# Kernel tuning notes

Hardware: AMD Instinct MI355X
Metric: run time of the kernel (lower is better)

Reference implementation:

```python
import math
import jax
import jax.numpy as jnp
from jax import lax

D_MODEL = 1024
BATCH = 4
SEQ = 8192
DEPTH = 4

GRID_W = 64
CTX_LEN = 256
HEAD_DIM = 64
A_HEADS = 4
A_KV_HEADS = 2
A_WIDTH = A_HEADS * HEAD_DIM
A_KV_WIDTH = A_KV_HEADS * HEAD_DIM
HY_WIDTH = 256
HY_ORDER = 2
HY_IN = (HY_ORDER + 1) * HY_WIDTH
HY_BANDS = 16
HY_EMB_DIM = 1 + 2 * HY_BANDS
HY_HIDDEN = 64
HY_FILTER_CH = 2 * HY_ORDER * HY_WIDTH
HY_FAST_DECAY = 0.3
HY_SLOW_DECAY = 1.5
HY_TARGET = 1e-2
D_HEADS = 4
D_VALUE_DIM = 2 * HEAD_DIM
D_WIDTH = D_HEADS * D_VALUE_DIM
D_QK_WIDTH = D_HEADS * 2 * HEAD_DIM
MIX_WIDTH = A_WIDTH + HY_WIDTH + D_WIDTH
IN_SPLITS = (A_WIDTH, A_WIDTH + A_KV_WIDTH, A_WIDTH + 2 * A_KV_WIDTH, A_WIDTH + 2 * A_KV_WIDTH + HY_IN, A_WIDTH + 2 * A_KV_WIDTH + HY_IN + D_QK_WIDTH, A_WIDTH + 2 * A_KV_WIDTH + HY_IN + 2 * D_QK_WIDTH)
IN_WIDTH = A_WIDTH + 2 * A_KV_WIDTH + HY_IN + 2 * D_QK_WIDTH + D_WIDTH
D_FF = 2816
ROPE_THETA = 10000.0
Q_BLOCK = 128
EPS = 1e-6


def rms_norm(x, g):
    xf = x.astype(jnp.float32)
    y = xf * lax.rsqrt(jnp.mean(xf * xf, axis=-1, keepdims=True) + EPS)
    return (y * g.astype(jnp.float32)).astype(x.dtype)


def modulate(h, shift, scale):
    return h * (1.0 + scale) + shift


def dwconv3(u, w, b):
    up = jnp.pad(u, ((0, 0), (1, 1), (0, 0)))
    return up[:, :-2] * w[0] + up[:, 1:-1] * w[1] + up[:, 2:] * w[2] + b


def axial_rope_tables(rows, cols):
    n_freq = HEAD_DIM // 4
    inv = ROPE_THETA ** (-jnp.arange(n_freq, dtype=jnp.float32) / n_freq)
    ang = jnp.concatenate([rows[:, None] * inv, cols[:, None] * inv], axis=-1)
    return jnp.cos(ang), jnp.sin(ang)


def apply_rope(x, cos, sin):
    t = x.shape[1]
    bshape = (t,) + (1,) * (x.ndim - 3) + (cos.shape[-1],)
    c = cos.reshape(bshape)
    s = sin.reshape(bshape)
    xf = x.astype(jnp.float32)
    x1 = xf[..., 0::2]
    x2 = xf[..., 1::2]
    out = jnp.stack([x1 * c - x2 * s, x1 * s + x2 * c], axis=-1).reshape(x.shape)
    return out.astype(x.dtype)


def sweep_attention(q, k, v):
    b, hk, g, n, d = q.shape
    nb = n // Q_BLOCK
    qb = jnp.moveaxis(q.reshape(b, hk, g, nb, Q_BLOCK, d), 3, 0)
    scale = d ** -0.5

    def one_block(qi):
        s = jnp.einsum('bkgqd,bksd->bkgqs', qi, k, preferred_element_type=jnp.float32) * scale
        p = jax.nn.softmax(s, axis=-1)
        return jnp.einsum('bkgqs,bksd->bkgqd', p.astype(v.dtype), v)

    o = lax.map(one_block, qb)
    return jnp.moveaxis(o, 0, 3).reshape(b, hk, g, n, v.shape[-1])


def gqa_attention(q, k, v):
    b, n, h, d = q.shape
    hk = k.shape[2]
    qg = q.reshape(b, n, hk, h // hk, d).transpose(0, 2, 3, 1, 4)
    o = sweep_attention(qg, k.transpose(0, 2, 1, 3), v.transpose(0, 2, 1, 3))
    return o.transpose(0, 3, 1, 2, 4).reshape(b, n, h * v.shape[-1])


def diff_attention(q, k, v, lam):
    vv = v.transpose(0, 2, 1, 3)

    def component(j):
        qj = q[..., j, :].transpose(0, 2, 1, 3)[:, :, None]
        kj = k[..., j, :].transpose(0, 2, 1, 3)
        return sweep_attention(qj, kj, vv)[:, :, 0]

    o = component(0) - lam.astype(v.dtype) * component(1)
    return o.transpose(0, 2, 1, 3)


def hyena_filters(n, fw1, fb1, fw2, fb2, fw3, fb3, freq):
    pos = jnp.arange(n, dtype=jnp.float32)
    t = (pos / max(n - 1, 1))[:, None]
    w = 2.0 * math.pi * pos[:, None] / n
    bands = jnp.linspace(1e-4, HY_BANDS - 1, HY_BANDS, dtype=jnp.float32)
    z = jnp.concatenate([t, jnp.cos(bands * w), -jnp.sin(bands * w)], axis=-1)
    h = jnp.sin(freq * (z.astype(fw1.dtype) @ fw1 + fb1))
    h = jnp.sin(freq * (h @ fw2 + fb2))
    h = (h @ fw3 + fb3).astype(jnp.float32)
    max_decay = math.log(HY_TARGET) / HY_FAST_DECAY
    min_decay = math.log(HY_TARGET) / HY_SLOW_DECAY
    deltas = jnp.linspace(min_decay, max_decay, HY_WIDTH, dtype=jnp.float32)
    decay = jnp.exp(-t * jnp.abs(deltas))
    h = h.reshape(n, 2, HY_ORDER, HY_WIDTH) * decay[:, None, None, :]
    return h / (jnp.sum(jnp.abs(h), axis=(0, 1), keepdims=True) + EPS)


def long_conv(u, h_fwd, h_bwd, bias):
    n = u.shape[1]
    k = jnp.concatenate([h_fwd, jnp.zeros_like(h_fwd[:1]), h_bwd[:0:-1]], axis=0)
    k_f = jnp.fft.rfft(k, n=2 * n, axis=0)
    u32 = u.astype(jnp.float32)
    y = jnp.fft.irfft(jnp.fft.rfft(u32, n=2 * n, axis=1) * k_f[None], n=2 * n, axis=1)[:, :n]
    return (y + u32 * bias.astype(jnp.float32)).astype(u.dtype)


def hyena(u, conv_w, conv_b, fw1, fb1, fw2, fb2, fw3, fb3, freq, bias):
    n = u.shape[1]
    u = dwconv3(u, conv_w, conv_b)
    v, x1, x2 = jnp.split(u, 3, axis=-1)
    h = hyena_filters(n, fw1, fb1, fw2, fb2, fw3, fb3, freq)
    z = x1 * long_conv(v, h[:, 0, 0], h[:, 1, 0], bias[0])
    return x2 * long_conv(z, h[:, 0, 1], h[:, 1, 1], bias[1])


def merge_groups(ya, yh, yd, g_out, w_out, lam_init):
    b, n = ya.shape[:2]
    ya = rms_norm(ya, g_out[:A_WIDTH])
    yh = rms_norm(yh, g_out[A_WIDTH:A_WIDTH + HY_WIDTH])
    yd = rms_norm(yd, g_out[A_WIDTH + HY_WIDTH:].reshape(D_HEADS, D_VALUE_DIM)) * (1.0 - lam_init)
    return jnp.concatenate([ya, yh, yd.reshape(b, n, D_WIDTH)], axis=-1) @ w_out


def token_mixers(h, hc, cos, sin, lam, lam_init, need_ctx, w_in, qn_a, kn_a, qn_d, kn_d, hy_conv_w, hy_conv_b, hy_fw1, hy_fb1, hy_fw2, hy_fb2, hy_fw3, hy_fb3, hy_freq, hy_bias, g_out, w_out):
    b, n = h.shape[:2]
    m = hc.shape[1]
    qa, ka, va, hy, qd, kd, vd = jnp.split(h @ w_in, IN_SPLITS, axis=-1)
    qa_c, ka_c, va_c, hy_c, qd_c, kd_c, vd_c = jnp.split(hc @ w_in, IN_SPLITS, axis=-1)
    ka = apply_rope(rms_norm(ka.reshape(b, n, A_KV_HEADS, HEAD_DIM), kn_a), cos, sin)
    va = va.reshape(b, n, A_KV_HEADS, HEAD_DIM)
    ka_c = rms_norm(ka_c.reshape(b, m, A_KV_HEADS, HEAD_DIM), kn_a)
    va_c = va_c.reshape(b, m, A_KV_HEADS, HEAD_DIM)
    qa = apply_rope(rms_norm(qa.reshape(b, n, A_HEADS, HEAD_DIM), qn_a), cos, sin)
    ya = gqa_attention(qa, jnp.concatenate([ka_c, ka], axis=1), jnp.concatenate([va_c, va], axis=1))
    kd = apply_rope(rms_norm(kd.reshape(b, n, D_HEADS, 2, HEAD_DIM), kn_d), cos, sin)
    vd = vd.reshape(b, n, D_HEADS, D_VALUE_DIM)
    kd_c = rms_norm(kd_c.reshape(b, m, D_HEADS, 2, HEAD_DIM), kn_d)
    vd_c = vd_c.reshape(b, m, D_HEADS, D_VALUE_DIM)
    qd = apply_rope(rms_norm(qd.reshape(b, n, D_HEADS, 2, HEAD_DIM), qn_d), cos, sin)
    yd = diff_attention(qd, jnp.concatenate([kd_c, kd], axis=1), jnp.concatenate([vd_c, vd], axis=1), lam)
    yh = hyena(hy, hy_conv_w, hy_conv_b, hy_fw1, hy_fb1, hy_fw2, hy_fb2, hy_fw3, hy_fb3, hy_freq, hy_bias)
    y = merge_groups(ya, yh, yd, g_out, w_out, lam_init)
    if not need_ctx:
        return y, None
    qa_c = rms_norm(qa_c.reshape(b, m, A_HEADS, HEAD_DIM), qn_a)
    ya_c = gqa_attention(qa_c, ka_c, va_c)
    qd_c = rms_norm(qd_c.reshape(b, m, D_HEADS, 2, HEAD_DIM), qn_d)
    yd_c = diff_attention(qd_c, kd_c, vd_c, lam)
    yh_c = hyena(hy_c, hy_conv_w, hy_conv_b, hy_fw1, hy_fb1, hy_fw2, hy_fb2, hy_fw3, hy_fb3, hy_freq, hy_bias)
    return y, merge_groups(ya_c, yh_c, yd_c, g_out, w_out, lam_init)


def conv_glu(h, w_up, conv_w, conv_b, w_down):
    a, v = jnp.split(h @ w_up, 2, axis=-1)
    a = dwconv3(a, conv_w, conv_b)
    return (jax.nn.gelu(a, approximate=True) * v) @ w_down


def setup_inputs(seed: int = 0) -> dict:
    key = jax.random.key(seed)
    keys = iter(jax.random.split(key, 40))

    def nrm(shape, scale):
        return jax.random.normal(next(keys), shape, jnp.float32) * scale

    def gain(shape):
        return 1.0 + nrm(shape, 0.02)

    L = DEPTH
    return {
        'x': nrm((BATCH, SEQ, D_MODEL), 1.0),
        'c': nrm((BATCH, D_MODEL), 1.0),
        'ctx': nrm((BATCH, CTX_LEN, D_MODEL), 1.0),
        'c_ctx': nrm((D_MODEL,), 1.0),
        'norm1_g': gain((L, D_MODEL)),
        'norm2_g': gain((L, D_MODEL)),
        'w_mod': nrm((L, D_MODEL, 6 * D_MODEL), 0.5 * D_MODEL ** -0.5),
        'b_mod': nrm((L, 6 * D_MODEL), 0.02),
        'w_in': nrm((L, D_MODEL, IN_WIDTH), D_MODEL ** -0.5),
        'qn_a': gain((L, HEAD_DIM)),
        'kn_a': gain((L, HEAD_DIM)),
        'qn_d': gain((L, HEAD_DIM)),
        'kn_d': gain((L, HEAD_DIM)),
        'lam_q1': nrm((L, HEAD_DIM), 0.1),
        'lam_k1': nrm((L, HEAD_DIM), 0.1),
        'lam_q2': nrm((L, HEAD_DIM), 0.1),
        'lam_k2': nrm((L, HEAD_DIM), 0.1),
        'hy_conv_w': nrm((L, 3, HY_IN), 3 ** -0.5),
        'hy_conv_b': nrm((L, HY_IN), 0.02),
        'hy_fw1': nrm((L, HY_EMB_DIM, HY_HIDDEN), HY_EMB_DIM ** -0.5),
        'hy_fb1': nrm((L, HY_HIDDEN), 0.5),
        'hy_fw2': nrm((L, HY_HIDDEN, HY_HIDDEN), HY_HIDDEN ** -0.5),
        'hy_fb2': nrm((L, HY_HIDDEN), 0.5),
        'hy_fw3': nrm((L, HY_HIDDEN, HY_FILTER_CH), HY_HIDDEN ** -0.5),
        'hy_fb3': nrm((L, HY_FILTER_CH), 0.02),
        'hy_freq': gain((L, HY_HIDDEN)),
        'hy_bias': nrm((L, HY_ORDER, HY_WIDTH), 0.1),
        'g_out': gain((L, MIX_WIDTH)),
        'w_out': nrm((L, MIX_WIDTH, D_MODEL), MIX_WIDTH ** -0.5),
        'w_up': nrm((L, D_MODEL, 2 * D_FF), D_MODEL ** -0.5),
        'ffn_conv_w': nrm((L, 3, D_FF), 3 ** -0.5),
        'ffn_conv_b': nrm((L, D_FF), 0.02),
        'w_down': nrm((L, D_FF, D_MODEL), D_FF ** -0.5),
    }


def reference(x, c, ctx, c_ctx, norm1_g, norm2_g, w_mod, b_mod, w_in, qn_a, kn_a, qn_d, kn_d, lam_q1, lam_k1, lam_q2, lam_k2, hy_conv_w, hy_conv_b, hy_fw1, hy_fb1, hy_fw2, hy_fb2, hy_fw3, hy_fb3, hy_freq, hy_bias, g_out, w_out, w_up, ffn_conv_w, ffn_conv_b, w_down):
    n_tok = x.shape[1]
    n_rows = n_tok // GRID_W
    rows = jnp.repeat(jnp.arange(n_rows, dtype=jnp.float32), GRID_W)
    cols = jnp.tile(jnp.arange(GRID_W, dtype=jnp.float32), n_rows)
    cos, sin = axial_rope_tables(rows, cols)
# ... rest of the reference not shown
```

## Files before the change

### kernel.hip

```cpp
#include <hip/hip_runtime.h>
#include <cstdio>
#include <cstdint>
__device__ __forceinline__ int lane_id_v() { int l; asm volatile("v_mbcnt_lo_u32_b32 %0, -1, 0\n\tv_mbcnt_hi_u32_b32 %0, -1, %0" : "=v"(l)); return l; }
namespace pg8 {
#define PG8_LAS __attribute__((address_space(3)))
typedef unsigned short bf16_t;
typedef short bf16x8 __attribute__((ext_vector_type(8)));
typedef float f32x4 __attribute__((ext_vector_type(4)));
typedef unsigned u32x4 __attribute__((ext_vector_type(4)));
constexpr int BM = 256, BK = 64, HALF = 128, HTB = HALF * BK * 2  , STAGE_BYTES = 8 * HTB, NXCD = 8, WGM = 8;

__host__ __device__ __forceinline__ int lds_byte(int r, int c) { const int st = (r >> 4) * 2 + (c >> 5), rr = r & 15, cc = c & 31, ob = rr * 64 + cc * 2; return st * 1024 + (ob ^ (((ob >> 9) & 1) << 5)); }
__host__ __device__ __forceinline__ void stage_rc(int b, int& R, int& C) { const int st = b / 1024, sb = b % 1024, swz = sb ^ (((sb >> 9) & 1) << 5); R = (st >> 1) * 16 + swz / 64; C = (st & 1) * 32 + (swz % 64) / 2; }
__host__ __device__ __forceinline__ int perm32(int rho) { const int n = rho >> 4, i = rho & 15; return 8 * (i >> 2) + 4 * n + (i & 3); }

struct Unit { int pm, pn; };
struct Gemm { const bf16_t* A; const bf16_t* Bt; int M, N, K; };

struct StaticOrder {
    int nM, nN, nwg, G, c;
    __host__ __device__ void init(int M, int N, int G_, int c_) { nM = M / BM; nN = N / BM; nwg = nM * nN; G = G_; c = c_; }
    __host__ __device__ bool next(int i, Unit& u) const {
        const long L = (long)i * G + c; if (L >= nwg) return false;
        int wgid = (int)L; { const int q = nwg / NXCD, r = nwg % NXCD, xcd = wgid % NXCD, off = wgid / NXCD; wgid = (xcd < r ? xcd * (q + 1) : r * (q + 1) + (xcd - r) * q) + off; }
// ... 517 lines not shown
#ifndef PROBE_PLAIN_LAUNCH
#define PROBE_PLAIN_LAUNCH 0
#endif
#ifndef EXTRA_SYNC
#define EXTRA_SYNC 0
#endif

__device__ __forceinline__ unsigned f2bf(float f) { unsigned u = __builtin_bit_cast(unsigned, f); return (u + 0x7fffu + ((u >> 16) & 1u)) >> 16; }
__device__ __forceinline__ unsigned pk2(float lo, float hi) { return f2bf(lo) | (f2bf(hi) << 16); }
__device__ __forceinline__ float bf2f(bf16_t u) { return __uint_as_float((unsigned)u << 16); }
__device__ __forceinline__ float bflo(unsigned w) { return __uint_as_float(w << 16); }
__device__ __forceinline__ float bfhi(unsigned w) { return __uint_as_float(w & 0xffff0000u); }
__device__ __forceinline__ float shx(float v, int m, int lane) { return __builtin_bit_cast(float, __builtin_amdgcn_ds_bpermute((lane ^ m) << 2, __builtin_bit_cast(int, v))); }
__device__ __forceinline__ float wave_sum(float v) {
    const int lane = lane_id_v();
#pragma unroll
    for (int o = 1; o < 64; o <<= 1) v += shx(v, o, lane);
    return v;
}
__device__ __forceinline__ float block_sum(float v, LAS float* RED, int tid) {
    v = wave_sum(v); __syncthreads(); if ((tid & 63) == 0) RED[tid >> 6] = v; __syncthreads();
    float s = 0.f;
#pragma unroll
    for (int w = 0; w < 8; ++w) s += RED[w];
    return s;
}

struct EpiGateRes {
    static constexpr bool PERM = false, AFTER_DRAIN = false;
    const float* base_lat; float* out_lat; const float* base_ctx; float* out_ctx; const float* gate; int row_off;
    __device__ __forceinline__ void operator()(const pg8::f32x4 (&acc)[2][2][4][2], const pg8::Unit& u, int wr, int wc, int fr, int fq) const {
        const int col0 = u.pn * 256 + wc * 32 + 4 * fq;
#pragma unroll
        for (int ai = 0; ai < 2; ++ai)
#pragma unroll
            for (int m = 0; m < 4; ++m) {
                const int r = row_off + u.pm * 256 + ai * 128 + wr * 64 + m * 16 + fr;
                const bool lat = r < ML; const int bi = lat ? (r >> 13) : 4;
                const size_t off = lat ? (size_t)r * 1024 : (size_t)(r - ML) * 1024;
                const float* bp = (lat ? base_lat : base_ctx) + off + col0; float* op = (lat ? out_lat : out_ctx) + off + col0;
                const float* gp = gate + bi * 6144 + col0;
#pragma unroll
                for (int bj = 0; bj < 2; ++bj)
#pragma unroll
                    for (int n = 0; n < 2; ++n) {
                        const pg8::f32x4 g4 = *(const pg8::f32x4*)(gp + bj * 128 + n * 16), b4 = *(const pg8::f32x4*)(bp + bj * 128 + n * 16);
                        *(pg8::f32x4*)(op + bj * 128 + n * 16) = b4 + g4 * acc[ai][bj][m][n];
                    }
            }
    }
};

__device__ __forceinline__ float dpp_ror1(float v) { return __builtin_bit_cast(float, __builtin_amdgcn_update_dpp(0, __builtin_bit_cast(int, v), 0x121, 0xF, 0xF, false)); }
__device__ __forceinline__ float dpp_rol1(float v) { return __builtin_bit_cast(float, __builtin_amdgcn_update_dpp(0, __builtin_bit_cast(int, v), 0x12F, 0xF, 0xF, false)); }
struct EpiGlu {
    static constexpr bool PERM = true, AFTER_DRAIN = false;
    bf16_t* G; const float* cw; const float* cb; int nrows;
    __device__ __forceinline__ void operator()(const pg8::f32x4 (&acc)[2][2][4][2], const pg8::Unit& u, int wr, int wc, int fr, int fq) const {
        const int ch0 = u.pn * 128 + wc * 32 + 8 * fq;
        float w0[8], w1[8], w2[8], bb[8];
#pragma unroll
        for (int hq = 0; hq < 2; ++hq) { const pg8::f32x4 q0 = *(const pg8::f32x4*)(cw + ch0 + 4 * hq), q1 = *(const pg8::f32x4*)(cw + DFF + ch0 + 4 * hq), q2 = *(const pg8::f32x4*)(cw + 2 * DFF + ch0 + 4 * hq), q3 = *(const pg8::f32x4*)(cb + ch0 + 4 * hq);
#pragma unroll
            for (int e = 0; e < 4; ++e) { w0[4 * hq + e] = q0[e]; w1[4 * hq + e] = q1[e]; w2[4 * hq + e] = q2[e]; bb[4 * hq + e] = q3[e]; } }
#pragma unroll
        for (int ai = 0; ai < 2; ++ai) {
            const int kb = u.pm * 4 + ai * 2 + wr;
#pragma unroll
            for (int m = 0; m < 4; ++m) {
                const int rl = 16 * m + fr, gr = 62 * kb - 1 + rl;
                bool first, last; if (gr < ML) { const int t = gr & 8191; first = t == 0; last = t == 8191; } else { const int t = (gr - ML) & 255; first = t == 0; last = t == 255; }
                float res[8];
#pragma unroll
                for (int n = 0; n < 2; ++n)
#pragma unroll
                    for (int e = 0; e < 4; ++e) {
                        const float x0 = acc[ai][0][m][n][e];
                        const float ru = dpp_ror1(x0), rd = dpp_rol1(x0);
                        const float rum = dpp_ror1(acc[ai][0][m > 0 ? m - 1 : 0][n][e]), rdp = dpp_rol1(acc[ai][0][m < 3 ? m + 1 : 3][n][e]);
                        float xu = fr == 0 ? rum : ru, xd = fr == 15 ? rdp : rd;
                        xu = first ? 0.f : xu; xd = last ? 0.f : xd;
                        const int c = 4 * n + e;
                        const float x = w0[c] * xu + w1[c] * x0 + w2[c] * xd + bb[c];
                        const float uu = 0.7978845608028654f * (x + 0.044715f * x * x * x);
                        const float th = 1.0f - 2.0f / (1.0f + __expf(2.0f * uu));
                        res[c] = 0.5f * x * (1.0f + th) * acc[ai][1][m][n][e];
                    }
                if (rl >= 1 && rl <= 62 && gr < nrows) { v4u o; o.x = pk2(res[0], res[1]); o.y = pk2(res[2], res[3]); o.z = pk2(res[4], res[5]); o.w = pk2(res[6], res[7]);
                    *(v4u*)(G + (size_t)gr * DFF + ch0) = o; }
            }
        }
    }
};

struct EpiInProj {
    static constexpr bool PERM = true, AFTER_DRAIN = false;
    bf16_t *qa, *ka, *va, *qd, *kd, *vd, *hyr, *hyrc; const float *qn_a, *kn_a, *qn_d, *kn_d; const cf* rope;
    __device__ __forceinline__ void operator()(const pg8::f32x4 (&acc)[2][2][4][2], const pg8::Unit& u, int wr, int wc, int fr, int fq) const {
        const int pn = u.pn, lane = fr + 16 * fq;
        bool normed, keyrow; const float* gain = qn_a; float scale = 1.f; bf16_t* dbase; int dpitch, dcol, nh = 1, hidx = 0;
        if (pn == 0) { normed = true; gain = qn_a; scale = attn_body::C2; dbase = qa; dpitch = 256; keyrow = false; dcol = wc * 64; }
        else if (pn == 1) { keyrow = true; dpitch = 64; nh = 2; dcol = 0; if (wc < 2) { normed = true; gain = kn_a; dbase = ka; hidx = wc; } else { normed = false; dbase = va; hidx = wc - 2; } }
        else if (pn < 5) { normed = false; dbase = hyr; dpitch = 0; keyrow = false; dcol = (pn - 2) * 256 + wc * 64; }
        else if (pn < 7) { normed = true; gain = qn_d; scale = attn_body::C2; dbase = qd; dpitch = 512; keyrow = false; dcol = ((pn - 5) * 4 + wc) * 64; }
        else if (pn < 9) { normed = true; gain = kn_d; dbase = kd; dpitch = 64; keyrow = true; nh = 8; hidx = (pn - 7) * 4 + wc; dcol = 0; }
        else { normed = false; dbase = vd; dpitch = 128; keyrow = true; nh = 4; hidx = (pn - 9) * 2 + (wc >> 1); dcol = (wc & 1) * 64; }
        pg8::f32x4 gg[2][2];
#pragma unroll
        for (int bj = 0; bj < 2; ++bj)
#pragma unroll
            for (int n = 0; n < 2; ++n) gg[bj][n] = *(const pg8::f32x4*)(gain + 32 * bj + 8 * fq + 4 * n);
#pragma unroll
        for (int ai = 0; ai < 2; ++ai)
#pragma unroll
            for (int m = 0; m < 4; ++m) {
                const int r = u.pm * 256 + ai * 128 + wr * 64 + m * 16 + fr;
                const bool lat = r < ML; int b, t; if (lat) { b = r >> 13; t = r & 8191; } else { b = (r - ML) >> 8; t = (r - ML) & 255; }
                const size_t drow = keyrow ? (size_t)(b * nh + hidx) * NKEY + (lat ? 256 + t : t) : (size_t)r;
                if (pn >= 2 && pn < 5) {
                    bf16_t* cbp = lat ? hyr + (size_t)b * 768 * 8192 + t : hyrc + (size_t)b * 768 * 256 + t; const size_t cst = lat ? 8192 : 256;
#pragma unroll
                    for (int bj = 0; bj < 2; ++bj)
#pragma unroll
                        for (int n = 0; n < 2; ++n)
#pragma unroll
                            for (int e = 0; e < 4; ++e) cbp[(size_t)(dcol + 32 * bj + 8 * fq + 4 * n + e) * cst] = (bf16_t)f2bf(acc[ai][bj][m][n][e]);
                    continue;
                }
                bf16_t* dp = dbase + drow * dpitch + dcol + 8 * fq;
                float rinv = 1.f;
                if (normed) { float ss = 0.f;
#pragma unroll
                    for (int bj = 0; bj < 2; ++bj)
#pragma unroll
                        for (int n = 0; n < 2; ++n) { const pg8::f32x4 x = acc[ai][bj][m][n]; ss += (x[0] * x[0] + x[1] * x[1]) + (x[2] * x[2] + x[3] * x[3]); }
                    ss += shx(ss, 16, lane); ss += shx(ss, 32, lane);
                    rinv = scale / sqrtf(ss * (1.0f / 64.0f) + EPSF); }
#pragma unroll
                for (int bj = 0; bj < 2; ++bj) {
                    pg8::f32x4 y0 = acc[ai][bj][m][0], y1 = acc[ai][bj][m][1];
                    if (normed) {
                        y0 = y0 * rinv * gg[bj][0]; y1 = y1 * rinv * gg[bj][1];
                        if (lat) { const int p = bj == 0 ? (t >> 6) : (t & 63); const pg8::f32x4* rp = (const pg8::f32x4*)(rope + p * 16 + 4 * fq); const pg8::f32x4 c01 = rp[0], c23 = rp[1];
                            const pg8::f32x4 z0 = {y0[0] * c01[0] - y0[1] * c01[1], y0[0] * c01[1] + y0[1] * c01[0], y0[2] * c01[2] - y0[3] * c01[3], y0[2] * c01[3] + y0[3] * c01[2]};
                            const pg8::f32x4 z1 = {y1[0] * c23[0] - y1[1] * c23[1], y1[0] * c23[1] + y1[1] * c23[0], y1[2] * c23[2] - y1[3] * c23[3], y1[2] * c23[3] + y1[3] * c23[2]};
                            y0 = z0; y1 = z1; }
                    }
                    v4u o; o.x = pk2(y0[0], y0[1]); o.y = pk2(y0[2], y0[3]); o.z = pk2(y1[0], y1[1]); o.w = pk2(y1[2], y1[3]);
                    *(v4u*)(dp + 32 * bj) = o;
                }
            }
    }
};

template <int PERM_UP = 0> __device__ __forceinline__ void transpose_item(const float* W, int K, int N, bf16_t* WT, LAS float* scr, int item, int lane) {
    const int nblk = N / 32, kb = item / nblk, nb = item % nblk, k0 = 64 * kb, n0 = 32 * nb;
#pragma unroll 8
    for (int i = 0; i < 32; ++i) { const int kk = 2 * i + (lane >> 5); scr[kk * 33 + (lane & 31)] = W[(size_t)(k0 + kk) * N + n0 + (lane & 31)]; }
    asm volatile("s_waitcnt lgkmcnt(0)" ::: "memory");
    const int c = lane & 7;
#pragma unroll
    for (int j = 0; j < 4; ++j) { const int n = (lane >> 3) + 8 * j; const LAS float* s = scr + (8 * c) * 33 + n;
        v4u o; o.x = pk2(s[0 * 33], s[1 * 33]); o.y = pk2(s[2 * 33], s[3 * 33]); o.z = pk2(s[4 * 33], s[5 * 33]); o.w = pk2(s[6 * 33], s[7 * 33]);
        int row = n0 + n; if (PERM_UP == 2) { const int nl = row & 255; row = (row & ~255) + 128 * ((nl >> 5) & 1) + 32 * (nl >> 6) + (nl & 31); }
        if (PERM_UP == 1) { const bool isv = row >= DFF; const int ch = isv ? row - DFF : row; row = (ch >> 7) * 256 + (isv ? 128 : 0) + (ch & 127); }
        *(v4u*)(WT + (size_t)row * K + k0 + 8 * c) = o; }
    asm volatile("s_waitcnt lgkmcnt(0)" ::: "memory");
}

__device__ __forceinline__ void norm_mod(const float* xl, const float* xc, const float* g, const float* mod, int shoff, int scoff, bf16_t* H, int nrows, int gw, int NGW, int lane, int rbeg = 0) {
    for (int r = rbeg + gw; r < nrows; r += 4 * NGW) {
        int rr[4]; const float* xp[4]; const float* mp[4];
#pragma unroll
        for (int k = 0; k < 4; ++k) { const int rk = r + k * NGW; rr[k] = rk < nrows ? rk : r; xp[k] = rr[k] < ML ? xl + (size_t)rr[k] * 1024 : xc + (size_t)(rr[k] - ML) * 1024; mp[k] = mod + (rr[k] < ML ? (rr[k] >> 13) : 4) * 6144; }
        f32x4 v[4][4]; float ss[4];
#pragma unroll
        for (int k = 0; k < 4; ++k)
#pragma unroll
            for (int j = 0; j < 4; ++j) v[k][j] = ((const f32x4*)xp[k])[lane + 64 * j];
#pragma unroll
        for (int k = 0; k < 4; ++k) { ss[k] = 0.f;
#pragma unroll
            for (int j = 0; j < 4; ++j) ss[k] += (v[k][j].x * v[k][j].x + v[k][j].y * v[k][j].y) + (v[k][j].z * v[k][j].z + v[k][j].w * v[k][j].w); }
#pragma unroll
        for (int o = 1; o < 64; o <<= 1) {
#pragma unroll
            for (int k = 0; k < 4; ++k) ss[k] += shx(ss[k], o, lane); }
#pragma unroll
        for (int j = 0; j < 4; ++j) { const int col = 4 * lane + 256 * j;
            const f32x4 g4 = *(const f32x4*)(g + col);
#pragma unroll
            for (int k = 0; k < 4; ++k) { if (k == 0 || r + k * NGW < nrows) {
                const float rinv = 1.0f / sqrtf(ss[k] * (1.0f / 1024.0f) + EPSF);
                const f32x4 sc4 = *(const f32x4*)(mp[k] + scoff + col), sh4 = *(const f32x4*)(mp[k] + shoff + col); const f32x4 o = (v[k][j] * rinv * g4) * (sc4 + 1.0f) + sh4;
                v2u w; w.x = pk2(o.x, o.y); w.y = pk2(o.z, o.w); *(v2u*)(H + (size_t)rr[k] * 1024 + col) = w; } }
        }
    }
}

struct DualOrder {
    pg8::StaticOrder base; int mode, c, pm0, nN, nextra;
    __device__ __forceinline__ bool next(int i, pg8::Unit& u) const {
        if (mode == 0) return base.next(i, u);
        if (i > 0 || c >= nextra) return false;
        u.pm = pm0 + c / nN; u.pn = c % nN; return true; }
    __device__ __forceinline__ void a_ready(const pg8::Unit&) const {}
    __device__ __forceinline__ void done(const pg8::Unit&) const {}
};

__device__ __forceinline__ cf mk2(float x, float y) { cf r; r.x = x; r.y = y; return r; }
__device__ __forceinline__ cf cmul(cf a, cf b) { return mk2(a.x * b.x - a.y * b.y, a.x * b.y + a.y * b.x); }
__device__ __forceinline__ cf cmulc(cf a, cf b) { return mk2(a.x * b.x + a.y * b.y, a.y * b.x - a.x * b.y); }
__device__ __forceinline__ cf ld_f2_l2(const cf* p) {
    const unsigned long long w = __hip_atomic_load((const unsigned long long*)p, __ATOMIC_RELAXED, __HIP_MEMORY_SCOPE_AGENT);
    return mk2(__uint_as_float((unsigned)w), __uint_as_float((unsigned)(w >> 32)));
}
__device__ __forceinline__ int PX(int i) { return i + (i >> 6); }
__device__ __forceinline__ cf twid(float frac) { return mk2(__builtin_amdgcn_cosf(frac), -__builtin_amdgcn_sinf(frac)); }
__device__ __forceinline__ void bfly4_fwd(cf& a0, cf& a1, cf& a2, cf& a3) {
    const cf s02 = a0 + a2, d02 = a0 - a2, s13 = a1 + a3, d13 = a1 - a3;
    a0 = s02 + s13; a2 = s02 - s13; a1 = mk2(d02.x + d13.y, d02.y - d13.x); a3 = mk2(d02.x - d13.y, d02.y + d13.x);
}
__device__ __forceinline__ void bfly4_inv(cf& a0, cf& a1, cf& a2, cf& a3) {
    const cf s02 = a0 + a2, d02 = a0 - a2, s13 = a1 + a3, d13 = a1 - a3;
    a0 = s02 + s13; a2 = s02 - s13; a1 = mk2(d02.x - d13.y, d02.y + d13.x); a3 = mk2(d02.x + d13.y, d02.y - d13.x);
}
template <int LG, bool INV> __device__ __forceinline__ void fft_pass2(LAS cf* X, int tid) {
    constexpr int L = 1 << LG, L16 = L >> 4, L4 = L >> 2; constexpr float fL = 1.0f / (float)L;
#pragma unroll 1
    for (int i = 0; i < 2; ++i) {
        const int it = tid + 512 * i; int g, j;
        if (LG == 14) { g = 0; j = it; } else if (LG == 10) { j = it & 63; g = it >> 6; } else { g = it & 255; j = it >> 8; }
        const int base = g * L + j;
        cf e[4][4];
#pragma unroll
        for (int r = 0; r < 4; ++r)
#pragma unroll
            for (int m = 0; m < 4; ++m) e[r][m] = X[PX(base + r * L16 + m * L4)];
        const cf v1 = twid((float)(4 * j) * fL), v2 = cmul(v1, v1), v3 = cmul(v2, v1);
        if (!INV) {
#pragma unroll
            for (int r = 0; r < 4; ++r) { bfly4_fwd(e[r][0], e[r][1], e[r][2], e[r][3]);
                const cf w1 = twid((float)(j + r * L16) * fL), w2 = cmul(w1, w1), w3 = cmul(w2, w1);
                e[r][1] = cmul(e[r][1], w1); e[r][2] = cmul(e[r][2], w2); e[r][3] = cmul(e[r][3], w3); }
#pragma unroll
            for (int p = 0; p < 4; ++p) { bfly4_fwd(e[0][p], e[1][p], e[2][p], e[3][p]); e[1][p] = cmul(e[1][p], v1); e[2][p] = cmul(e[2][p], v2); e[3][p] = cmul(e[3][p], v3); }
        } else {
#pragma unroll
            for (int p = 0; p < 4; ++p) { e[1][p] = cmulc(e[1][p], v1); e[2][p] = cmulc(e[2][p], v2); e[3][p] = cmulc(e[3][p], v3); bfly4_inv(e[0][p], e[1][p], e[2][p], e[3][p]); }
#pragma unroll
            for (int r = 0; r < 4; ++r) { const cf w1 = twid((float)(j + r * L16) * fL), w2 = cmul(w1, w1), w3 = cmul(w2, w1);
                e[r][1] = cmulc(e[r][1], w1); e[r][2] = cmulc(e[r][2], w2); e[r][3] = cmulc(e[r][3], w3); bfly4_inv(e[r][0], e[r][1], e[r][2], e[r][3]); }
        }
#pragma unroll
        for (int r = 0; r < 4; ++r)
#pragma unroll
            for (int m = 0; m < 4; ++m) X[PX(base + r * L16 + m * L4)] = e[r][m];
    }
    __syncthreads();
}
__device__ __forceinline__ void fft_last_fwd(LAS cf* X, int tid, cf* KFW, float bias, float scale) {
#pragma unroll 2
    for (int i = 0; i < 8; ++i) { const int it = tid + 512 * i, g = it & 255, k = it >> 8, base = g * 64 + 4 * k;
        cf e0 = X[PX(base)], e1 = X[PX(base + 1)], e2 = X[PX(base + 2)], e3 = X[PX(base + 3)];
        bfly4_fwd(e0, e1, e2, e3);
        if (KFW) { cf* o = KFW + (4 * k) * 256 + g; o[0] = mk2((e0.x + bias) * scale, e0.y * scale); o[256] = mk2((e1.x + bias) * scale, e1.y * scale); o[512] = mk2((e2.x + bias) * scale, e2.y * scale); o[768] = mk2((e3.x + bias) * scale, e3.y * scale); }
        else { X[PX(base)] = e0; X[PX(base + 1)] = e1; X[PX(base + 2)] = e2; X[PX(base + 3)] = e3; } }
    __syncthreads();
}
__device__ __forceinline__ void fft_first_inv_mul(LAS cf* X, int tid, const cf* KFR) {
#pragma unroll 2
    for (int i = 0; i < 8; ++i) { const int it = tid + 512 * i, g = it & 255, k = it >> 8, base = g * 64 + 4 * k; const cf* q = KFR + (4 * k) * 256 + g;
        cf e0 = cmul(X[PX(base)], ld_f2_l2(q)), e1 = cmul(X[PX(base + 1)], ld_f2_l2(q + 256)), e2 = cmul(X[PX(base + 2)], ld_f2_l2(q + 512)), e3 = cmul(X[PX(base + 3)], ld_f2_l2(q + 768));
        bfly4_inv(e0, e1, e2, e3);
        X[PX(base)] = e0; X[PX(base + 1)] = e1; X[PX(base + 2)] = e2; X[PX(base + 3)] = e3; }
    __syncthreads();
}
__device__ __forceinline__ void fft_mid_mul(LAS cf* X, int tid, const cf* KFR) {
#pragma unroll 2
    for (int i = 0; i < 8; ++i) { const int it = tid + 512 * i, g = it & 255, k = it >> 8, base = g * 64 + 4 * k; const cf* q = KFR + (4 * k) * 256 + g;
        cf e0 = X[PX(base)], e1 = X[PX(base + 1)], e2 = X[PX(base + 2)], e3 = X[PX(base + 3)];
        const cf k0 = ld_f2_l2(q), k1 = ld_f2_l2(q + 256), k2 = ld_f2_l2(q + 512), k3 = ld_f2_l2(q + 768);
        bfly4_fwd(e0, e1, e2, e3);
        e0 = cmul(e0, k0); e1 = cmul(e1, k1); e2 = cmul(e2, k2); e3 = cmul(e3, k3);
        bfly4_inv(e0, e1, e2, e3);
        X[PX(base)] = e0; X[PX(base + 1)] = e1; X[PX(base + 2)] = e2; X[PX(base + 3)] = e3; }
    __syncthreads();
}
__device__ __forceinline__ void fft_fwd_lds(LAS cf* X, int tid) { fft_pass2<14, false>(X, tid); fft_pass2<10, false>(X, tid); fft_pass2<6, false>(X, tid); }
__device__ __forceinline__ void fft_inv_lds(LAS cf* X, int tid) { fft_pass2<6, true>(X, tid); fft_pass2<10, true>(X, tid); fft_pass2<14, true>(X, tid); }
__device__ __forceinline__ void conv8(const bf16_t* p, int c, int n, float w0, float w1, float w2, float b, float (&o)[8]) {
// ... 146 lines not shown
            H2[i] = sinf(FB[128 + j] * s); }
        __syncthreads();
#pragma unroll 1
        for (int half = 0; half < 2; ++half) { const int q = tid + 512 * half, c = q & 255;
            float w[64];
#pragma unroll
            for (int e = 0; e < 64; ++e) w[e] = fw3[(size_t)e * 1024 + q];
            const float b3 = fb3[q], adelta = 3.0701134573253945f + (float)c * ((15.350567286626973f - 3.0701134573253945f) / 255.0f);
#pragma unroll 1
            for (int p = 0; p < npos; ++p) { float s = b3;
#pragma unroll
                for (int e = 0; e < 64; ++e) s += H2[p * 64 + e] * w[e];
                const bool isc = p == 32; const int n = isc ? item : item * 32 + p; const float t = (float)n / (isc ? 255.0f : 8191.0f);
                float* dst = isc ? FILTC + (size_t)q * 256 : FILT + (size_t)q * 8192;
                dst[n] = s * expf(-t * adelta); }
        }
    }
    __syncthreads();
    }
}

__global__ void __launch_bounds__(NTHR, 2) fwd_mega(Args a) {
    extern __shared__ __attribute__((aligned(16))) unsigned char lds_raw[];
    cg::grid_group grid = cg::this_grid();
    LAS unsigned char* lds = (LAS unsigned char*)lds_raw;
    const int G = gridDim.x, bx = blockIdx.x;
    const int NGW = G * 8;
const int wave0 = __builtin_amdgcn_readfirstlane(threadIdx.x >> 6);
#define PHASE_IDS int tid = wave0 * 64 + lane_id_v(); asm volatile("" : "+v"(tid)); const int lane = tid & 63, wave = __builtin_amdgcn_readfirstlane(tid >> 6); const int gw = bx * 8 + wave; (void)lane; (void)gw;

    volatile LAS unsigned* MISC = (volatile LAS unsigned*)(lds + 147392);
    if (threadIdx.x < 16) MISC[threadIdx.x] = 0u;
    __syncthreads();
    const XcdBarrier xbar = xcd_barrier_post((unsigned*)a.ws, MISC + 8);
    if (threadIdx.x == 0) MISC[2] = xb_add((unsigned*)a.ws + 4096 + 64 * xbar.x, 1u);
    {
        PHASE_IDS
        LAS float* S = (LAS float*)lds; LAS float* RED = S + 5 * 1024;
        const float* c = a.in[opq(1)]; const float* cctx = a.in[opq(3)];
        for (int i = tid; i < 5 * 1024; i += NTHR) { const float v = i < 4096 ? c[i] : cctx[i - 4096]; S[i] = v / (1.f + expf(-v)); }
        __syncthreads();
        const float* wmod = a.in[opq(6)]; const float* bmod = a.in[opq(7)];
        for (int item = bx; item < 384; item += G) {
            const int l = item / 96, cgi = item % 96, ks = tid >> 6, jl = tid & 63, col = cgi * 64 + jl;
            const float* w = wmod + ((size_t)l * 1024 + ks * 128) * 6144 + col;
            float a0 = 0.f, a1 = 0.f, a2 = 0.f, a3 = 0.f, a4 = 0.f;
#pragma unroll 8
            for (int k = 0; k < 128; ++k) { const float wv = w[(size_t)k * 6144]; const int kk = ks * 128 + k;
                a0 += S[kk] * wv; a1 += S[1024 + kk] * wv; a2 += S[2048 + kk] * wv; a3 += S[3072 + kk] * wv; a4 += S[4096 + kk] * wv; }
            RED[(ks * 5 + 0) * 64 + jl] = a0; RED[(ks * 5 + 1) * 64 + jl] = a1; RED[(ks * 5 + 2) * 64 + jl] = a2; RED[(ks * 5 + 3) * 64 + jl] = a3; RED[(ks * 5 + 4) * 64 + jl] = a4;
            __syncthreads();
            if (tid < 320) { const int bi = tid >> 6, j = tid & 63; float s = bmod[l * 6144 + cgi * 64 + j];
#pragma unroll
                for (int k2 = 0; k2 < 8; ++k2) s += RED[(k2 * 5 + bi) * 64 + j];
                MOD[((size_t)l * 5 + bi) * 6144 + cgi * 64 + j] = s; }
            __syncthreads();
        }
        if (bx == 0 && wave < 4) { const int l = wave;
            const float s1 = wave_sum(a.in[opq(13)][l * 64 + lane] * a.in[opq(14)][l * 64 + lane]), s2 = wave_sum(a.in[opq(15)][l * 64 + lane] * a.in[opq(16)][l * 64 + lane]);
            if (lane == 0) LAM[l] = expf(s1) - expf(s2) + (0.8f - 0.6f * expf(-0.3f * (float)l)); }
        const int gt = bx * NTHR + tid;
        if (gt < 2048) { const int p = gt >> 4, f = gt & 15; const float inv = powf(10000.0f, -(float)f / 16.0f); float sn, cs; sincosf((float)p * inv, &sn, &cs); ROPE[gt] = mk2(cs, sn); }
        for (int m = gt; m < FFTN; m += G * NTHR) { float sn, cs; sincospif((float)m / 8192.0f, &sn, &cs); TW[m] = mk2(cs, -sn); }
    }
    if (PROBE_PLAIN_LAUNCH) xcd_barrier(xbar, wave0); else grid.sync();
    if (threadIdx.x == 0) {
        bool ok = (G % 8 == 0) && xbar.x < 8u;
        for (int j = 0; j < 8; ++j) ok = ok && (xb_ld((unsigned*)a.ws + 4096 + 64 * j) == (unsigned)(G / 8));
        const unsigned rk = MISC[2];
        MISC[0] = ok ? rk * 8u + xbar.x : (unsigned)bx;
        MISC[1] = ok ? xbar.x * (unsigned)(G / 8) + rk : (unsigned)((G % 8 == 0) ? (bx % 8) * (G / 8) + bx / 8 : bx);
    }
    __syncthreads();
    const int cbx = __builtin_amdgcn_readfirstlane((int)MISC[0]), vcu = __builtin_amdgcn_readfirstlane((int)MISC[1]);

    for (int l = 0; l < DEPTH; ++l) {
        const bool need_ctx = l < DEPTH - 1;
        const float* xl = l == 0 ? a.in[opq(0)] : OUT; const float* xc = l == 0 ? a.in[opq(2)] : CTXX;
        const float* modl = MOD + (size_t)l * 5 * 6144;
        for (int rep_ = 0; rep_ < REP_PREP; ++rep_) {
            PHASE_IDS
            __syncthreads();
            prep_work(a, lds, l, need_ctx, bx, G, l == 0, true, tid, lane, wave);
            norm_mod(xl, xc, a.in[opq(4)] + l * 1024, modl, 0, 1024, H, MT, gw, NGW, lane, l == 0 ? 0 : ML);
        }
        xcd_barrier(xbar, wave0);
        {
            pg8::Gemm g{H, WIN, MT, INW, 1024}; pg8::StaticOrder S; S.init(MT, INW, G, cbx);
            EpiInProj E{QA, KA, VA, QD, KD, VD, HYR, HYRC, a.in[opq(9)] + l * 64, a.in[opq(10)] + l * 64, a.in[opq(11)] + l * 64, a.in[opq(12)] + l * 64, ROPE};
            pg8::gemm_phase<EpiInProj, pg8::StaticOrder, PG8_ALIGN, PG8_SP2>(lds, g, S, E, wave0);
        }
        xcd_barrier(xbar, wave0);
        {
            PHASE_IDS
            LAS cf* X = (LAS cf*)lds; LAS float* RED = (LAS float*)(lds + 135168);
            const float* cw = a.in[opq(17)] + l * 3 * 768; const float* cb = a.in[opq(18)] + l * 768; const float* hb_ = a.in[opq(26)] + l * 512;
            for (int rep_ = 0; rep_ < REP_HY; ++rep_) for (int c = vcu; c < 256; c += G) {
                const float wv0 = cw[c], wv1 = cw[768 + c], wv2 = cw[1536 + c], bv = cb[c];
                const float wa0 = cw[256 + c], wa1 = cw[768 + 256 + c], wa2 = cw[1536 + 256 + c], ba = cb[256 + c];
                const float wb0 = cw[512 + c], wb1 = cw[768 + 512 + c], wb2 = cw[1536 + 512 + c], bb = cb[512 + c];
                const float bias1 = hb_[c], bias2 = hb_[256 + c];
                cf* KF = KFB + (size_t)c * 2 * FFTN;
                const int cw = 8 * (lane & 7) + (lane >> 3);
                for (int o = 0; o < 2; ++o) {
                    const float* hf = FILT + ((size_t)(0 * 2 + o) * 256 + c) * 8192; const float* hb = FILT + ((size_t)(1 * 2 + o) * 256 + c) * 8192;
                    float s = 0.f; for (int i = tid; i < 8192; i += NTHR) s += fabsf(hf[i]) + fabsf(hb[i]);
                    s = block_sum(s, RED, tid); const float inv = 1.0f / (s + EPSF);
                    for (int i = tid; i < 8192; i += NTHR) { X[PX(i)] = mk2(hf[i] * inv, 0.f); X[PX(8192 + i)] = (i == 0) ? mk2(0.f, 0.f) : mk2(hb[8192 - i] * inv, 0.f); }
                    __syncthreads();
                    fft_fwd_lds(X, tid);
                    fft_last_fwd(X, tid, KF + o * FFTN, o == 0 ? bias1 : bias2, 1.0f / FFTN);
                }
                __threadfence(); __syncthreads();
                for (int bp = 0; bp < 2; ++bp) {
                    const int b0 = 2 * bp, b1 = b0 + 1;
                    const bf16_t* pv0 = HYR + ((size_t)b0 * 768 + c) * 8192; const bf16_t* pv1 = HYR + ((size_t)b1 * 768 + c) * 8192;
#pragma unroll 1
                    for (int k = 0; k < 2; ++k) { const int ch = 64 * (wave + 8 * k) + cw; float u0[8], u1[8];
                        conv8(pv0, ch, 8192, wv0, wv1, wv2, bv, u0); conv8(pv1, ch, 8192, wv0, wv1, wv2, bv, u1);
#pragma unroll
                        for (int e = 0; e < 8; ++e) { X[PX(8 * ch + e)] = mk2(u0[e], u1[e]); X[PX(8192 + 8 * ch + e)] = mk2(0.f, 0.f); } }
                    __syncthreads();
                    fft_fwd_lds(X, tid); fft_mid_mul(X, tid, KF); fft_inv_lds(X, tid);
#pragma unroll 1
                    for (int k = 0; k < 2; ++k) { const int ch = 64 * (wave + 8 * k) + cw; float a0_[8], a1_[8];
                        conv8(pv0 + 256 * 8192, ch, 8192, wa0, wa1, wa2, ba, a0_); conv8(pv1 + 256 * 8192, ch, 8192, wa0, wa1, wa2, ba, a1_);
#pragma unroll
                        for (int e = 0; e < 8; ++e) { const cf cv = X[PX(8 * ch + e)]; X[PX(8 * ch + e)] = mk2(a0_[e] * cv.x, a1_[e] * cv.y); X[PX(8192 + 8 * ch + e)] = mk2(0.f, 0.f); } }
                    __syncthreads();
                    fft_fwd_lds(X, tid); fft_mid_mul(X, tid, KF + FFTN); fft_inv_lds(X, tid);
#pragma unroll 1
                    for (int k = 0; k < 2; ++k) { const int ch = 64 * (wave + 8 * k) + cw; float x0_[8], x1_[8];
                        conv8(pv0 + 512 * 8192, ch, 8192, wb0, wb1, wb2, bb, x0_); conv8(pv1 + 512 * 8192, ch, 8192, wb0, wb1, wb2, bb, x1_);
                        f32x4 o0a, o0b, o1a, o1b;
#pragma unroll
                        for (int e = 0; e < 4; ++e) { const cf ca = X[PX(8 * ch + e)], cb2 = X[PX(8 * ch + 4 + e)]; o0a[e] = x0_[e] * ca.x; o1a[e] = x1_[e] * ca.y; o0b[e] = x0_[4 + e] * cb2.x; o1b[e] = x1_[4 + e] * cb2.y; }
                        float* y0p = YH + ((size_t)b0 * 256 + c) * 8192 + 8 * ch; float* y1p = YH + ((size_t)b1 * 256 + c) * 8192 + 8 * ch;
                        *(f32x4*)y0p = o0a; *(f32x4*)(y0p + 4) = o0b; *(f32x4*)y1p = o1a; *(f32x4*)(y1p + 4) = o1b; }
                    __syncthreads();
                }
                if (need_ctx) {
                    int tidc = tid; asm volatile("" : "+v"(tidc));
                    LAS float* KC = (LAS float*)lds; LAS float* U = KC + 1024; LAS float* XA = U + 1024; LAS float* XB = XA + 1024; LAS float* Z1 = XB + 1024;
                    for (int o = 0; o < 2; ++o) {
                        const float* hf = FILTC + ((size_t)(0 * 2 + o) * 256 + c) * 256; const float* hb = FILTC + ((size_t)(1 * 2 + o) * 256 + c) * 256;
                        const float f_ = tid < 256 ? hf[tid] : 0.f, b_ = tid < 256 ? hb[tid] : 0.f;
                        float s = fabsf(f_) + fabsf(b_);
                        s = block_sum(s, RED, tid); const float inv = 1.0f / (s + EPSF);
                        if (tid < 256) { KC[o * 512 + 255 + tid] = f_ * inv; if (tid > 0) KC[o * 512 + 255 - tid] = b_ * inv; }
                    }
#pragma unroll 1
                    for (int k = 0; k < 2; ++k) { const int i = tidc + 512 * k, b = i >> 8, t = i & 255; const bf16_t* p = HYRC + ((size_t)b * 768 + c) * 256;
                        U[i] = hy_in(p, t, 256, wv0, wv1, wv2, bv); XA[i] = hy_in(p + 256 * 256, t, 256, wa0, wa1, wa2, ba); XB[i] = hy_in(p + 512 * 256, t, 256, wb0, wb1, wb2, bb); }
                    __syncthreads();
#pragma unroll 1
                    for (int k = 0; k < 2; ++k) { const int i = tidc + 512 * k, b = i >> 8, t = i & 255; float acc = 0.f; const LAS float* kp = KC + 255 + t; const LAS float* up = U + b * 256;
#pragma unroll 8
                        for (int s = 0; s < 256; ++s) acc += kp[-s] * up[s];
                        Z1[i] = XA[i] * (acc + bias1 * U[i]); }
                    __syncthreads();
#pragma unroll 1
                    for (int k = 0; k < 2; ++k) { const int i = tidc + 512 * k, b = i >> 8, t = i & 255; float acc = 0.f; const LAS float* kp = KC + 512 + 255 + t; const LAS float* up = Z1 + b * 256;
#pragma unroll 8
                        for (int s = 0; s < 256; ++s) acc += kp[-s] * up[s];
                        YHC[((size_t)b * 256 + c) * 256 + t] = XB[i] * (acc + bias2 * Z1[i]); }
                    __syncthreads();
                }
            }
            for (int rep_ = 0; rep_ < REP_ATT; ++rep_) {
                const int nA = 16 * 32 + (need_ctx ? 16 : 0), nC = 32 * 32 + (need_ctx ? 32 : 0);
                for (int u = vcu; u < nA; u += G) {
                    const bool isc = u >= 16 * 32; const int hu = isc ? u - 16 * 32 : (u >> 5), qb = u & 31, b = hu >> 2, k = hu & 3, row0 = isc ? ML + b * 256 : b * 8192 + qb * 256;
                    attn_body::attn_unit<8, false, 256, 64, 64, 1280>((const attn_body::bf16*)(QA + k * 64 + (size_t)row0 * 256), (const attn_body::bf16*)(KA + (size_t)(b * 2 + (k >> 1)) * NKEY * 64), (const attn_body::bf16*)(VA + (size_t)(b * 2 + (k >> 1)) * NKEY * 64),
                        (attn_body::bf16*)(YRAW + k * 64 + (size_t)row0 * 1280), isc ? 4 : 132, (char*)lds_raw, wave0);
                }
                for (int u = vcu; u < nC; u += G) {
                    const bool isc = u >= 32 * 32; const int hu = isc ? u - 32 * 32 : (u >> 5), qb = u & 31, b = hu >> 3, h = (hu & 7) >> 1, j = hu & 1, row0 = isc ? ML + b * 256 : b * 8192 + qb * 256;
                    attn_body::attn_unit<8, true, 512, 64, 128, 1280>((const attn_body::bf16*)(QD + (h * 2 + j) * 64 + (size_t)row0 * 512), (const attn_body::bf16*)(KD + (size_t)(b * 8 + h * 2 + j) * NKEY * 64), (const attn_body::bf16*)(VD + (size_t)(b * 4 + h) * NKEY * 128),
                        (attn_body::bf16*)(YRAW + 256 + j * 512 + h * 128 + (size_t)row0 * 1280), isc ? 4 : 132, (char*)lds_raw, wave0);
                }
            }
        }
        xcd_barrier(xbar, wave0);
        for (int rep_ = 0; rep_ < REP_MERGE; ++rep_) {
            PHASE_IDS
            LAS float* S = (LAS float*)lds;
            const float* go = a.in[opq(27)] + l * 1024;
            const float lam = LAM[l], lam_init = 0.8f - 0.6f * expf(-0.3f * (float)l);
            const int ntile = need_ctx ? 528 : 512;
            for (int tl = bx; tl < ntile; tl += G) {
                const int r0 = tl * 64; const float* yb; int cstride;
                if (r0 < ML) { yb = YH + (size_t)(r0 >> 13) * 256 * 8192 + (r0 & 8191); cstride = 8192; } else { const int rr = r0 - ML; yb = YHC + (size_t)(rr >> 8) * 256 * 256 + (rr & 255); cstride = 256; }
                for (int i = 0; i < 32; ++i) { const int c = i * 8 + wave; S[lane * 257 + c] = yb[(size_t)c * cstride + lane]; }
                __syncthreads();
                for (int k = 0; k < 8; ++k) {
                    const int row = wave * 8 + k, r = r0 + row; const bf16_t* yr = YRAW + (size_t)r * 1280; bf16_t* hr = H + (size_t)r * 1024;
                    { const v2u w = *(const v2u*)(yr + 4 * lane); const float y0 = bflo(w.x), y1 = bfhi(w.x), y2 = bflo(w.y), y3 = bfhi(w.y);
                      const float ss = wave_sum(y0 * y0 + y1 * y1 + y2 * y2 + y3 * y3); const float rinv = 1.0f / sqrtf(ss * (1.0f / 256.0f) + EPSF);
                      const f32x4 g4 = *(const f32x4*)(go + 4 * lane); v2u o; o.x = pk2(y0 * rinv * g4.x, y1 * rinv * g4.y); o.y = pk2(y2 * rinv * g4.z, y3 * rinv * g4.w); *(v2u*)(hr + 4 * lane) = o; }
                    { const float y0 = S[row * 257 + 4 * lane], y1 = S[row * 257 + 4 * lane + 1], y2 = S[row * 257 + 4 * lane + 2], y3 = S[row * 257 + 4 * lane + 3];
                      const float ss = wave_sum(y0 * y0 + y1 * y1 + y2 * y2 + y3 * y3); const float rinv = 1.0f / sqrtf(ss * (1.0f / 256.0f) + EPSF);
                      const f32x4 g4 = *(const f32x4*)(go + 256 + 4 * lane); v2u o; o.x = pk2(y0 * rinv * g4.x, y1 * rinv * g4.y); o.y = pk2(y2 * rinv * g4.z, y3 * rinv * g4.w); *(v2u*)(hr + 256 + 4 * lane) = o; }
                    { const v4u w0 = *(const v4u*)(yr + 256 + 8 * lane), w1 = *(const v4u*)(yr + 768 + 8 * lane);
                      float d[8];
                      d[0] = bflo(w0.x) - lam * bflo(w1.x); d[1] = bfhi(w0.x) - lam * bfhi(w1.x); d[2] = bflo(w0.y) - lam * bflo(w1.y); d[3] = bfhi(w0.y) - lam * bfhi(w1.y);
                      d[4] = bflo(w0.z) - lam * bflo(w1.z); d[5] = bfhi(w0.z) - lam * bfhi(w1.z); d[6] = bflo(w0.w) - lam * bflo(w1.w); d[7] = bfhi(w0.w) - lam * bfhi(w1.w);
                      float ss = 0.f;
#pragma unroll
                      for (int q = 0; q < 8; ++q) ss += d[q] * d[q];
                      ss += shx(ss, 1, lane); ss += shx(ss, 2, lane); ss += shx(ss, 4, lane); ss += shx(ss, 8, lane);
                      const float rinv = (1.0f - lam_init) / sqrtf(ss * (1.0f / 128.0f) + EPSF);
                      const f32x4 ga = *(const f32x4*)(go + 512 + 8 * lane), gb = *(const f32x4*)(go + 512 + 8 * lane + 4);
                      v4u o; o.x = pk2(d[0] * rinv * ga.x, d[1] * rinv * ga.y); o.y = pk2(d[2] * rinv * ga.z, d[3] * rinv * ga.w); o.z = pk2(d[4] * rinv * gb.x, d[5] * rinv * gb.y); o.w = pk2(d[6] * rinv * gb.z, d[7] * rinv * gb.w);
                      *(v4u*)(hr + 512 + 8 * lane) = o; }
                }
                __syncthreads();
            }
        }
        xcd_barrier(xbar, wave0);
        for (int es_ = 0; es_ < EXTRA_SYNC; ++es_) xcd_barrier(xbar, wave0);
        const int M5 = need_ctx ? MT : ML;
        {
            pg8::Gemm g{H, WOUT, M5, 1024, 1024}; pg8::StaticOrder S; S.init(M5, 1024, G, cbx);
            EpiGateRes E{xl, OUT, xc, CTXX, modl + 2048, 0};
            pg8::gemm_phase<EpiGateRes, pg8::StaticOrder, PG8_ALIGN, PG8_SP2>(lds, g, S, E, wave0);
            for (int rep_ = 1; rep_ < REP_GEMM2; ++rep_) { EpiGateRes E2{OUT, OUT, CTXX, CTXX, (const float*)(wsb(a.ws) + 65536), 0}; pg8::gemm_phase<EpiGateRes, pg8::StaticOrder, PG8_ALIGN, PG8_SP2>(lds, g, S, E2, wave0); }
        }
        xcd_barrier(xbar, wave0);
        for (int rep_ = 0; rep_ < REP_N2; ++rep_) { PHASE_IDS norm_mod(OUT, CTXX, a.in[opq(5)] + l * 1024, modl, 3072, 4096, H, M5, gw, NGW, lane); }
        xcd_barrier(xbar, wave0);
        {
            const int ntm = (M5 + 247) / 248;
            pg8::Gemm g{H - 1024, WUP, ntm * 256, 2 * DFF, 1024}; pg8::StaticOrder S; S.init(ntm * 256, 2 * DFF, G, cbx);
            EpiGlu E{GB, a.in[opq(30)] + (size_t)l * 3 * DFF, a.in[opq(31)] + l * DFF, M5};
            pg8::gemm_phase<EpiGlu, pg8::StaticOrder, PG8_ALIGN, PG8_SP2, true>(lds, g, S, E, wave0);
        }
        xcd_barrier(xbar, wave0);
        for (int part = 0; part < (need_ctx ? 2 : 1); ++part) {
            pg8::Gemm g{GB, WDN, M5, 1024, DFF}; DualOrder S; S.base.init(ML, 1024, G, cbx); S.mode = part; S.c = cbx; S.pm0 = ML / 256; S.nN = 4; S.nextra = 16;
            EpiGateRes E{OUT, OUT, CTXX, CTXX, modl + 5120, 0};
            pg8::gemm_phase<EpiGateRes, DualOrder, PG8_ALIGN, PG8_SP2>(lds, g, S, E, wave0);
            if (part == 0 && need_ctx) xcd_barrier(xbar, wave0);
            if (part == 1 && cbx >= 16) { PHASE_IDS __syncthreads();
                prep_work(a, lds, l + 1, l + 1 < DEPTH - 1, cbx - 16, G - 16, true, false, tid, lane, wave);
                norm_mod(OUT, CTXX, a.in[opq(4)] + (l + 1) * 1024, MOD + (size_t)(l + 1) * 5 * 6144, 0, 1024, H, ML, (cbx - 16) * 8 + wave, (G - 16) * 8, lane); }
        }
        xcd_barrier(xbar, wave0);
    }
}

extern "C" void kernel_launch(void* const* d_in, const int* in_sizes, int n_in, void* d_out, int out_size, void* d_ws, size_t ws_size, hipStream_t stream) {
    static int grid = 0;
    if (grid == 0) {
        if (n_in != 33 || out_size != ML * DMOD || ws_size < WS_END) { fprintf(stderr, "kernel_launch: unexpected shapes: n_in %d out %d ws %zu (need %zu)\n", n_in, out_size, ws_size, (size_t)WS_END); grid = -1; return; }
        int dev = 0, cus = 0, per_cu = 0;
        if (hipGetDevice(&dev) != hipSuccess || hipDeviceGetAttribute(&cus, hipDeviceAttributeMultiprocessorCount, dev) != hipSuccess) { grid = -1; return; }
        if (hipFuncSetAttribute((const void*)fwd_mega, hipFuncAttributeMaxDynamicSharedMemorySize, LDS_BYTES) != hipSuccess) { fprintf(stderr, "kernel_launch: hipFuncSetAttribute failed\n"); grid = -1; return; }
        if (hipOccupancyMaxActiveBlocksPerMultiprocessor(&per_cu, (const void*)fwd_mega, NTHR, LDS_BYTES) != hipSuccess || per_cu < 1) { fprintf(stderr, "kernel_launch: occupancy query says %d\n", per_cu); }
        (void)hipGetLastError();
        grid = cus;
    }
    if (grid < 0) return;
    Args a{};
    for (int i = 0; i < 33; ++i) a.in[i] = (const float*)d_in[i];
    a.out = (float*)d_out; a.ws = (unsigned char*)d_ws;
    if (hipMemsetAsync(d_ws, 0, 32768, stream) != hipSuccess) { fprintf(stderr, "kernel_launch: memset failed\n"); return; }
    void* args[] = {&a};
#if PROBE_PLAIN_LAUNCH
    hipLaunchKernelGGL(fwd_mega, dim3(grid), dim3(NTHR), LDS_BYTES, stream, a); const hipError_t e = hipPeekAtLastError(); (void)args;
#else
    const hipError_t e = hipLaunchCooperativeKernel((const void*)fwd_mega, dim3(grid), dim3(NTHR), args, LDS_BYTES, stream);
#endif
    if (e != hipSuccess) fprintf(stderr, "kernel_launch: cooperative launch failed: %s (grid %d)\n", hipGetErrorString(e), grid);
}
```

Measured before the change: 10.93 ms.

## Rework FFN down-proj tail scheduling and use exp2/rcp GELU-tanh in GLU epilogue

Removes the two-part DualOrder down-projection that ran the latent tiles, synchronized, then computed context tiles while idle workgroups prefetched the next layer's prep and norm. It is replaced by a single static-order GEMM over all rows, with next-layer prep_work run on the workgroups left idle in the last wave. The next-layer latent norm_mod goes back to the start-of-layer norm pass, so it is no longer overlapped. The GLU epilogue's tanh-GELU is rewritten as x*sigmoid via exp2 and the rcp intrinsic, trimming math instructions at some cost in precision.

```diff
diff --git a/kernel.hip b/kernel.hip
--- a/kernel.hip
+++ b/kernel.hip
@@ -623,9 +623,8 @@
                         xu = first ? 0.f : xu; xd = last ? 0.f : xd;
                         const int c = 4 * n + e;
                         const float x = w0[c] * xu + w1[c] * x0 + w2[c] * xd + bb[c];
-                        const float uu = 0.7978845608028654f * (x + 0.044715f * x * x * x);
-                        const float th = 1.0f - 2.0f / (1.0f + __expf(2.0f * uu));
-                        res[c] = 0.5f * x * (1.0f + th) * acc[ai][1][m][n][e];
+                        const float u2 = -2.302208198f * (x + 0.044715f * x * x * x);
+                        res[c] = x * __builtin_amdgcn_rcpf(1.0f + __builtin_amdgcn_exp2f(u2)) * acc[ai][1][m][n][e];
                     }
                 if (rl >= 1 && rl <= 62 && gr < nrows) { v4u o; o.x = pk2(res[0], res[1]); o.y = pk2(res[2], res[3]); o.z = pk2(res[4], res[5]); o.w = pk2(res[6], res[7]);
                     *(v4u*)(G + (size_t)gr * DFF + ch0) = o; }
@@ -709,8 +708,8 @@
     asm volatile("s_waitcnt lgkmcnt(0)" ::: "memory");
 }
 
-__device__ __forceinline__ void norm_mod(const float* xl, const float* xc, const float* g, const float* mod, int shoff, int scoff, bf16_t* H, int nrows, int gw, int NGW, int lane, int rbeg = 0) {
-    for (int r = rbeg + gw; r < nrows; r += 4 * NGW) {
+__device__ __forceinline__ void norm_mod(const float* xl, const float* xc, const float* g, const float* mod, int shoff, int scoff, bf16_t* H, int nrows, int gw, int NGW, int lane) {
+    for (int r = gw; r < nrows; r += 4 * NGW) {
         int rr[4]; const float* xp[4]; const float* mp[4];
 #pragma unroll
         for (int k = 0; k < 4; ++k) { const int rk = r + k * NGW; rr[k] = rk < nrows ? rk : r; xp[k] = rr[k] < ML ? xl + (size_t)rr[k] * 1024 : xc + (size_t)(rr[k] - ML) * 1024; mp[k] = mod + (rr[k] < ML ? (rr[k] >> 13) : 4) * 6144; }
@@ -738,16 +737,6 @@
         }
     }
 }
-
-struct DualOrder {
-    pg8::StaticOrder base; int mode, c, pm0, nN, nextra;
-    __device__ __forceinline__ bool next(int i, pg8::Unit& u) const {
-        if (mode == 0) return base.next(i, u);
-        if (i > 0 || c >= nextra) return false;
-        u.pm = pm0 + c / nN; u.pn = c % nN; return true; }
-    __device__ __forceinline__ void a_ready(const pg8::Unit&) const {}
-    __device__ __forceinline__ void done(const pg8::Unit&) const {}
-};
 
 __device__ __forceinline__ cf mk2(float x, float y) { cf r; r.x = x; r.y = y; return r; }
 __device__ __forceinline__ cf cmul(cf a, cf b) { return mk2(a.x * b.x - a.y * b.y, a.x * b.y + a.y * b.x); }
@@ -1060,7 +1049,7 @@
             PHASE_IDS
             __syncthreads();
             prep_work(a, lds, l, need_ctx, bx, G, l == 0, true, tid, lane, wave);
-            norm_mod(xl, xc, a.in[opq(4)] + l * 1024, modl, 0, 1024, H, MT, gw, NGW, lane, l == 0 ? 0 : ML);
+            norm_mod(xl, xc, a.in[opq(4)] + l * 1024, modl, 0, 1024, H, MT, gw, NGW, lane);
         }
         xcd_barrier(xbar, wave0);
         {
@@ -1214,14 +1203,12 @@
             pg8::gemm_phase<EpiGlu, pg8::StaticOrder, PG8_ALIGN, PG8_SP2, true>(lds, g, S, E, wave0);
         }
         xcd_barrier(xbar, wave0);
-        for (int part = 0; part < (need_ctx ? 2 : 1); ++part) {
-            pg8::Gemm g{GB, WDN, M5, 1024, DFF}; DualOrder S; S.base.init(ML, 1024, G, cbx); S.mode = part; S.c = cbx; S.pm0 = ML / 256; S.nN = 4; S.nextra = 16;
+        {
+            pg8::Gemm g{GB, WDN, M5, 1024, DFF}; pg8::StaticOrder S; S.init(M5, 1024, G, cbx);
             EpiGateRes E{OUT, OUT, CTXX, CTXX, modl + 5120, 0};
-            pg8::gemm_phase<EpiGateRes, DualOrder, PG8_ALIGN, PG8_SP2>(lds, g, S, E, wave0);
-            if (part == 0 && need_ctx) xcd_barrier(xbar, wave0);
-            if (part == 1 && cbx >= 16) { PHASE_IDS __syncthreads();
-                prep_work(a, lds, l + 1, l + 1 < DEPTH - 1, cbx - 16, G - 16, true, false, tid, lane, wave);
-                norm_mod(OUT, CTXX, a.in[opq(4)] + (l + 1) * 1024, MOD + (size_t)(l + 1) * 5 * 6144, 0, 1024, H, ML, (cbx - 16) * 8 + wave, (G - 16) * 8, lane); }
+            pg8::gemm_phase<EpiGateRes, pg8::StaticOrder, PG8_ALIGN, PG8_SP2>(lds, g, S, E, wave0);
+            if (l + 1 < DEPTH) { const int units = (M5 >> 8) * 4, first = units % G;
+                if (cbx >= first) { PHASE_IDS __syncthreads(); prep_work(a, lds, l + 1, l + 1 < DEPTH - 1, cbx - first, G - first, true, false, tid, lane, wave); } }
         }
         xcd_barrier(xbar, wave0);
     }
```

Result: no change. 10.83 ms (-1.0%).
